# Performance work log

Measured on AMD Instinct MI355X. Metric: run time of the kernel, lower is better.

The kernel has to match this reference:

```python
import jax, jax.numpy as jnp
from jax import lax

D_MODEL = 1024
BATCH = 16
SEQ = 4096
DEPTH = 4

HEAD_DIM = 64
RMS_EPS = 1e-6
A_WIDTH = D_MODEL // 2
A_HEADS = A_WIDTH // HEAD_DIM
DECAY_LORA = 64
AAA_LORA = 64
GATE_LORA = 128
GN_EPS = 64e-5
B_WIDTH = D_MODEL // 2
B_GROUPS = 4
B_GROUP_DIM = B_WIDTH // B_GROUPS
CHUNK = 128
LN_EPS = 1e-5
OFF_K = A_WIDTH
OFF_V = 2 * A_WIDTH
OFF_W = 3 * A_WIDTH
OFF_A = OFF_W + DECAY_LORA
OFF_G = OFF_A + AAA_LORA
A_COLS = OFF_G + GATE_LORA
IN_COLS = A_COLS + 2 * B_WIDTH
Q_HEADS = D_MODEL // HEAD_DIM
KV_HEADS = 4
Q_PER_KV = Q_HEADS // KV_HEADS
WINDOW = 128
ROPE_THETA = 10000.0
QKV_COLS = (Q_HEADS + 2 * KV_HEADS) * HEAD_DIM
D_FF = 2816
N_EVEN = (DEPTH + 1) // 2
N_ODD = DEPTH // 2


def rms_norm(x, gain, eps=RMS_EPS):
    xf = x.astype(jnp.float32)
    y = xf * lax.rsqrt(jnp.mean(xf * xf, axis=-1, keepdims=True) + eps)
    return (y * gain.astype(jnp.float32)).astype(x.dtype)


def layer_norm(x, gain, bias, eps=LN_EPS):
    xf = x.astype(jnp.float32)
    mu = jnp.mean(xf, axis=-1, keepdims=True)
    var = jnp.mean(jnp.square(xf - mu), axis=-1, keepdims=True)
    return ((xf - mu) * lax.rsqrt(var + eps) * gain.astype(jnp.float32) + bias.astype(jnp.float32)).astype(x.dtype)


def swiglu_ffn(x, w_gate, w_up, w_down):
    return (jax.nn.silu(x @ w_gate) * (x @ w_up)) @ w_down


def token_shift(z):
    return jnp.pad(z, ((0, 0), (1, 0), (0, 0)))[:, :-1]


def rope(x, cos, sin):
    x1, x2 = jnp.split(x, 2, axis=-1)
    return jnp.concatenate([x1 * cos - x2 * sin, x2 * cos + x1 * sin], axis=-1).astype(x.dtype)


def rwkv7_scan(r, w, k, v, a, b):
    def step(S, inp):
        r_t, w_t, k_t, v_t, a_t, b_t = inp
        sa = jnp.einsum('bhij,bhj->bhi', S, a_t)
        S = S * w_t[:, :, None, :] + sa[..., None] * b_t[:, :, None, :] + v_t[..., None] * k_t[:, :, None, :]
        return S, jnp.einsum('bhij,bhj->bhi', S, r_t)
    xs = tuple(jnp.moveaxis(t.astype(jnp.float32), 1, 0) for t in (r, w, k, v, a, b))
    bsz, _, heads, dim = r.shape
    s0 = jnp.zeros((bsz, heads, dim, dim), jnp.float32)
    _, y = lax.scan(step, s0, xs)
    return jnp.moveaxis(y, 0, 1)


def rwkv_gmlp_mixer(h, w_in, mu_shift, w0, w_decay_up, a0, w_aaa_up, w_gate_up, k_k, k_a, r_k,
                    gn_gain, gn_bias, sg_ln_gain, sg_ln_bias, w_spatial, b_spatial, w_out):
    bsz, t_len, _ = h.shape
    z = h @ w_in
    z_a, z_b = z[..., :A_COLS], z[..., A_COLS:]

    z_a = z_a + (token_shift(z_a) - z_a) * mu_shift
    r, k, v, xw, xa, xg = jnp.split(z_a, [OFF_K, OFF_V, OFF_W, OFF_A, OFF_G], axis=-1)
    w_log = -jax.nn.softplus(-(w0 + jnp.tanh(xw) @ w_decay_up)) - 0.5
    decay = jnp.exp(-jnp.exp(w_log.astype(jnp.float32)))
    iclr = jax.nn.sigmoid(a0 + xa @ w_aaa_up)
    gate = jax.nn.sigmoid(xg) @ w_gate_up
    heads = lambda t: t.reshape(bsz, t_len, A_HEADS, HEAD_DIM)
    kk = heads(k * k_k).astype(jnp.float32)
    kk = kk / jnp.maximum(jnp.sqrt(jnp.sum(kk * kk, axis=-1, keepdims=True)), 1e-12)
    k = k * (1.0 + (iclr - 1.0) * k_a)
    r_h, k_h, v_h, a_h = heads(r), heads(k), heads(v), heads(iclr)
    y = rwkv7_scan(r_h, heads(decay), k_h, v_h, -kk, kk * a_h.astype(jnp.float32))
    mu = jnp.mean(y, axis=-1, keepdims=True)
    var = jnp.mean(jnp.square(y - mu), axis=-1, keepdims=True)
    y = ((y - mu) * lax.rsqrt(var + GN_EPS)).reshape(bsz, t_len, A_WIDTH)
    y = (y * gn_gain.astype(jnp.float32) + gn_bias.astype(jnp.float32)).astype(h.dtype)
    bonus = (jnp.sum(r_h * k_h * r_k, axis=-1, keepdims=True) * v_h).reshape(bsz, t_len, A_WIDTH)
    y_a = (y + bonus) * gate

    z_b = jax.nn.gelu(z_b, approximate=False)
    u, s = jnp.split(z_b, 2, axis=-1)
    s = layer_norm(s, sg_ln_gain, sg_ln_bias)
    s = s.reshape(bsz, t_len // CHUNK, CHUNK, B_GROUPS, B_GROUP_DIM)
    causal = jnp.tril(jnp.ones((CHUNK, CHUNK), dtype=bool))
    w_s = jnp.where(causal[None], w_spatial, jnp.zeros((), w_spatial.dtype))
    s = jnp.einsum('gts,bcsgd->bctgd', w_s, s) + b_spatial.T[None, None, :, :, None]
    y_b = u * s.reshape(bsz, t_len, B_WIDTH)

    return jnp.concatenate([y_a, y_b], axis=-1) @ w_out


def swa_sink_attention(h, cos, sin, w_qkv, b_qkv, q_norm, k_norm, sinks, w_o, b_o):
    bsz, t_len, _ = h.shape
    nb = t_len // WINDOW
    qkv = h @ w_qkv + b_qkv
    q, k, v = jnp.split(qkv, [Q_HEADS * HEAD_DIM, (Q_HEADS + KV_HEADS) * HEAD_DIM], axis=-1)
    q = rope(rms_norm(q.reshape(bsz, t_len, Q_HEADS, HEAD_DIM), q_norm), cos, sin)
    k = rope(rms_norm(k.reshape(bsz, t_len, KV_HEADS, HEAD_DIM), k_norm), cos, sin)
    v = v.reshape(bsz, t_len, KV_HEADS, HEAD_DIM)

    q_blk = q.reshape(bsz, nb, WINDOW, KV_HEADS, Q_PER_KV, HEAD_DIM).transpose(1, 0, 2, 3, 4, 5)

    def band(t):
        tb = t.reshape(bsz, nb, WINDOW, KV_HEADS, HEAD_DIM)
        prev = jnp.pad(tb, ((0, 0), (1, 0), (0, 0), (0, 0), (0, 0)))[:, :-1]
        return jnp.concatenate([prev, tb], axis=2).transpose(1, 0, 2, 3, 4)

    k_band, v_band = band(k), band(v)
    qi = jnp.arange(WINDOW)[:, None]
    kj = jnp.arange(2 * WINDOW)[None, :]
    dist = qi + WINDOW - kj
    in_window = (dist >= 0) & (dist < WINDOW)
    scale = HEAD_DIM ** -0.5
    sink = sinks.astype(jnp.float32).reshape(KV_HEADS, Q_PER_KV)[None, :, :, None]

    def block(args):
        n, qb, kb, vb = args
        s = jnp.einsum('bqhgd,bkhd->bhgqk', qb, kb, preferred_element_type=jnp.float32) * scale
        valid = in_window & ((n > 0) | (kj >= WINDOW))
        s = jnp.where(valid, s, -jnp.inf)
        m = jnp.maximum(jnp.max(s, axis=-1), sink)
        p = jnp.exp(s - m[..., None])
        denom = jnp.sum(p, axis=-1) + jnp.exp(sink - m)
        o = jnp.einsum('bhgqk,bkhd->bqhgd', p, vb.astype(jnp.float32))
        return (o / denom.transpose(0, 3, 1, 2)[..., None]).astype(qb.dtype)

    o = lax.map(block, (jnp.arange(nb), q_blk, k_band, v_band))
    o = o.transpose(1, 0, 2, 3, 4, 5).reshape(bsz, t_len, Q_HEADS * HEAD_DIM)
    return o @ w_o + b_o


def setup_inputs(seed: int = 0) -> dict:
    key = jax.random.key(seed)
    ks = iter(jax.random.split(key, 40))
    nrm = lambda shape, scale: scale * jax.random.normal(next(ks), shape, jnp.float32)
    d = D_MODEL
    inp = {}
    inp["x"] = nrm((BATCH, SEQ, d), 1.0)
    inp["positions"] = jnp.broadcast_to(jnp.arange(SEQ, dtype=jnp.int32)[None, :], (BATCH, SEQ)).astype(jnp.int32)
    inp["ffn1_norm"] = 1.0 + nrm((DEPTH, d), 0.1)
    inp["ffn1_w_gate"] = nrm((DEPTH, d, D_FF), d ** -0.5)
    inp["ffn1_w_up"] = nrm((DEPTH, d, D_FF), d ** -0.5)
    inp["ffn1_w_down"] = nrm((DEPTH, D_FF, d), D_FF ** -0.5)
    inp["mix_norm"] = 1.0 + nrm((DEPTH, d), 0.1)
    inp["ffn2_norm"] = 1.0 + nrm((DEPTH, d), 0.1)
    inp["ffn2_w_gate"] = nrm((DEPTH, d, D_FF), d ** -0.5)
    inp["ffn2_w_up"] = nrm((DEPTH, d, D_FF), d ** -0.5)
    inp["ffn2_w_down"] = nrm((DEPTH, D_FF, d), D_FF ** -0.5)
    inp["ab_w_in"] = nrm((N_EVEN, d, IN_COLS), d ** -0.5)
    inp["ab_mu_shift"] = jax.random.uniform(next(ks), (N_EVEN, A_COLS), jnp.float32)
    inp["rwkv_w0"] = -2.0 + nrm((N_EVEN, A_WIDTH), 0.7)
    inp["rwkv_w_decay_up"] = nrm((N_EVEN, DECAY_LORA, A_WIDTH), 0.5 * DECAY_LORA ** -0.5)
    inp["rwkv_a0"] = nrm((N_EVEN, A_WIDTH), 0.1)
    inp["rwkv_w_aaa_up"] = nrm((N_EVEN, AAA_LORA, A_WIDTH), 0.5 * AAA_LORA ** -0.5)
    inp["rwkv_w_gate_up"] = nrm((N_EVEN, GATE_LORA, A_WIDTH), GATE_LORA ** -0.5)
    inp["rwkv_k_k"] = 0.85 + nrm((N_EVEN, A_WIDTH), 0.1)
    inp["rwkv_k_a"] = 1.0 + nrm((N_EVEN, A_WIDTH), 0.1)
    inp["rwkv_r_k"] = nrm((N_EVEN, A_HEADS, HEAD_DIM), 0.1)
    inp["rwkv_gn_gain"] = 1.0 + nrm((N_EVEN, A_WIDTH), 0.1)
    inp["rwkv_gn_bias"] = nrm((N_EVEN, A_WIDTH), 0.02)
    inp["sg_ln_gain"] = 1.0 + nrm((N_EVEN, B_WIDTH), 0.1)
    inp["sg_ln_bias"] = nrm((N_EVEN, B_WIDTH), 0.02)
    inp["sg_w_spatial"] = nrm((N_EVEN, B_GROUPS, CHUNK, CHUNK), 0.5 * CHUNK ** -0.5)
    inp["sg_b_spatial"] = 1.0 + nrm((N_EVEN, B_GROUPS, CHUNK), 0.1)
    inp["ab_w_out"] = nrm((N_EVEN, A_WIDTH + B_WIDTH, d), (A_WIDTH + B_WIDTH) ** -0.5)
    inp["attn_w_qkv"] = nrm((N_ODD, d, QKV_COLS), d ** -0.5)
    inp["attn_b_qkv"] = nrm((N_ODD, QKV_COLS), 0.02)
    inp["attn_q_norm"] = 1.0 + nrm((N_ODD, HEAD_DIM), 0.1)
    inp["attn_k_norm"] = 1.0 + nrm((N_ODD, HEAD_DIM), 0.1)
    inp["attn_sinks"] = nrm((N_ODD, Q_HEADS), 1.0)
    inp["attn_w_o"] = nrm((N_ODD, Q_HEADS * HEAD_DIM, d), (Q_HEADS * HEAD_DIM) ** -0.5)
    inp["attn_b_o"] = nrm((N_ODD, d), 0.02)
    return inp


def reference(x, positions, ffn1_norm, ffn1_w_gate, ffn1_w_up, ffn1_w_down, mix_norm,
              ffn2_norm, ffn2_w_gate, ffn2_w_up, ffn2_w_down,
# ... rest of the reference not shown
```

## Files before the change

kernel.hip:

```cpp
#include <hip/hip_runtime.h>
#include <hip/hip_cooperative_groups.h>
#include <cstdio>
#include <cstdint>
#include <cmath>
namespace pg8 {
#define PG8_LAS __attribute__((address_space(3)))
typedef unsigned short bf16_t;
typedef short bf16x8 __attribute__((ext_vector_type(8)));
typedef float f32x4 __attribute__((ext_vector_type(4)));
typedef unsigned u32x4 __attribute__((ext_vector_type(4)));
constexpr int BM = 256, BK = 64, HALF = 128, HTB = HALF * BK * 2  , STAGE_BYTES = 8 * HTB, NXCD = 8, WGM = 8;

__host__ __device__ __forceinline__ int lds_byte(int r, int c) { const int st = (r >> 4) * 2 + (c >> 5), rr = r & 15, cc = c & 31, ob = rr * 64 + cc * 2; return st * 1024 + (ob ^ (((ob >> 9) & 1) << 5)); }
__host__ __device__ __forceinline__ void stage_rc(int b, int& R, int& C) { const int st = b / 1024, sb = b % 1024, swz = sb ^ (((sb >> 9) & 1) << 5); R = (st >> 1) * 16 + swz / 64; C = (st & 1) * 32 + (swz % 64) / 2; }
__host__ __device__ __forceinline__ int perm32(int rho) { const int n = rho >> 4, i = rho & 15; return 8 * (i >> 2) + 4 * n + (i & 3); }

struct Unit { int pm, pn; };
struct Gemm { const bf16_t* A; const bf16_t* Bt; int M, N, K; };

struct StaticOrder {
    int nM, nN, nwg, G, c;
    __host__ __device__ void init(int M, int N, int G_, int c_) { nM = M / BM; nN = N / BM; nwg = nM * nN; G = G_; c = c_; }
    __host__ __device__ bool next(int i, Unit& u) const {
        const long L = (long)i * G + c; if (L >= nwg) return false;
        int wgid = (int)L; { const int q = nwg / NXCD, r = nwg % NXCD, xcd = wgid % NXCD, off = wgid / NXCD; wgid = (xcd < r ? xcd * (q + 1) : r * (q + 1) + (xcd - r) * q) + off; }
        const int nig = WGM * nN, gid = wgid / nig, fm = gid * WGM, gsz = (nM - fm) < WGM ? (nM - fm) : WGM;
        u.pm = fm + ((wgid % nig) % gsz); u.pn = (wgid % nig) / gsz; return true;
    }
    __device__ __forceinline__ void a_ready(const Unit&) const {}
    __device__ __forceinline__ void done(const Unit&) const {}
};
__device__ __forceinline__ unsigned cvt_pk_bf16(float lo, float hi) { unsigned r; asm volatile("v_cvt_pk_bf16_f32 %0, %1, %2" : "=v"(r) : "v"(lo), "v"(hi)); return r; }
typedef float f32x2 __attribute__((ext_vector_type(2)));
__device__ __forceinline__ f32x2 gelu_pk(f32x2 v) {
    const f32x2 av = __builtin_elementwise_abs(v), d = av * 0.2316418882f + 1.0f;
    f32x2 t; t.x = __builtin_amdgcn_rcpf(d.x); t.y = __builtin_amdgcn_rcpf(d.y);
    f32x2 q = t * 0.5307027145f + (-0.7265760135f); q = q * t + 0.7107068705f; q = q * t + (-0.142248368f); q = q * t + 0.127414796f; q = q * t;
    const f32x2 s = (v * v) * (-0.72134752044f);
    f32x2 e; e.x = __builtin_amdgcn_exp2f(s.x); e.y = __builtin_amdgcn_exp2f(s.y);
    const f32x2 m = v * (q * e), r = v - m;
    f32x2 o; o.x = v.x < 0.f ? m.x : r.x; o.y = v.y < 0.f ? m.y : r.y; return o;
}
typedef unsigned u32x2 __attribute__((ext_vector_type(2)));
typedef __bf16 bf16x2_t __attribute__((ext_vector_type(2)));
__device__ __forceinline__ unsigned pk2(float lo, float hi) { f32x2 v = {lo, hi}; bf16x2_t b = __builtin_convertvector(v, bf16x2_t); return __builtin_bit_cast(unsigned, b); }
__device__ __forceinline__ float fast_sigmoid(float x) { return __builtin_amdgcn_rcpf(1.0f + __builtin_amdgcn_exp2f(-1.4426950408889634f * x)); }

__device__ __forceinline__ float row_rs(const float* ss, int r, int fq) { const f32x4 a = *(const f32x4*)(ss + (size_t)r * 16 + 4 * fq);
    float t = (a[0] + a[1]) + (a[2] + a[3]); t += __shfl_xor(t, 16); t += __shfl_xor(t, 32); return __builtin_amdgcn_rsqf(t * (1.0f / 1024.0f) + 1e-6f); }
struct EpiSwiglu {
    static constexpr bool PERM = true, AFTER_DRAIN = false, WIDE = false;
    bf16_t* H; int ldh; const float* ss;
    __device__ __forceinline__ void operator()(const f32x4 (&acc)[2][2][4][2], const Unit& u, int wr, int wc, int fr, int fq) const {
        const int row0 = u.pm * BM + wr * 64 + fr; const int col0 = u.pn * HALF + wc * 32 + 8 * fq;
        float rsv[2][4];
#pragma unroll
        for (int ai = 0; ai < 2; ++ai)
#pragma unroll
            for (int m = 0; m < 4; ++m) rsv[ai][m] = row_rs(ss, row0 + ai * HALF + m * 16, fq);
#pragma unroll
        for (int ai = 0; ai < 2; ++ai)
#pragma unroll
            for (int m = 0; m < 4; ++m) { const int r = row0 + ai * HALF + m * 16; const float rs = rsv[ai][m], rs2 = rs * rs, nl = -1.4426950408889634f * rs;
                unsigned w[4];
#pragma unroll
                for (int n = 0; n < 2; ++n) { const f32x4 g = acc[ai][0][m][n], gu = g * acc[ai][1][m][n] * rs2, ge = g * nl; float hv[4];
#pragma unroll
                    for (int e = 0; e < 4; ++e) hv[e] = gu[e] * __builtin_amdgcn_rcpf(1.0f + __builtin_amdgcn_exp2f(ge[e]));
                    w[2 * n] = pk2(hv[0], hv[1]); w[2 * n + 1] = pk2(hv[2], hv[3]); }
                *(u32x4*)(H + (size_t)r * ldh + col0) = (u32x4){w[0], w[1], w[2], w[3]}; }
    }
};
struct EpiResid {
    static constexpr bool PERM = true, AFTER_DRAIN = false, WIDE = true;
    bf16_t* hi; const bf16_t* lo_in; bf16_t* lo_out;
    float* fout;
    float* ssn; const float* bias; float scale;
    __device__ __forceinline__ void operator()(const f32x4 (&acc)[2][2][4][2], const Unit& u, int wr, int wc, int fr, int fq) const {
        const int row0 = u.pm * BM + wr * 64 + fr; const int col0 = u.pn * BM + wc * 64 + 8 * fq;
        float sacc[2][4];
#pragma unroll
        for (int ai = 0; ai < 2; ++ai)
#pragma unroll
            for (int m = 0; m < 4; ++m) sacc[ai][m] = 0.f;
#pragma unroll
        for (int b = 0; b < 3; ++b) {
            u32x4 rh[6], rl[6];
#pragma unroll
            for (int k = 0; k < 6; ++k) { const int gi = 6 * b + k; if (gi >= 16) break; const int ai = gi >> 3, m = (gi >> 1) & 3, bj = gi & 1;
                const size_t c = (size_t)(row0 + ai * HALF + m * 16) * 1024 + col0 + bj * 32; rh[k] = *(const u32x4*)(hi + c); rl[k] = *(const u32x4*)(lo_in + c); }
#pragma unroll
            for (int k = 0; k < 6; ++k) { const int gi = 6 * b + k; if (gi >= 16) break; const int ai = gi >> 3, m = (gi >> 1) & 3, bj = gi & 1;
                const size_t c = (size_t)(row0 + ai * HALF + m * 16) * 1024 + col0 + bj * 32; const u32x4 h = rh[k], l = rl[k];
                const f32x4 b0 = {__uint_as_float(h.x << 16) + __uint_as_float(l.x << 16), __uint_as_float(h.x & 0xffff0000u) + __uint_as_float(l.x & 0xffff0000u),
                                  __uint_as_float(h.y << 16) + __uint_as_float(l.y << 16), __uint_as_float(h.y & 0xffff0000u) + __uint_as_float(l.y & 0xffff0000u)};
                const f32x4 b1 = {__uint_as_float(h.z << 16) + __uint_as_float(l.z << 16), __uint_as_float(h.z & 0xffff0000u) + __uint_as_float(l.z & 0xffff0000u),
                                  __uint_as_float(h.w << 16) + __uint_as_float(l.w << 16), __uint_as_float(h.w & 0xffff0000u) + __uint_as_float(l.w & 0xffff0000u)};
                f32x4 v0 = b0 + acc[ai][bj][m][0] * scale, v1 = b1 + acc[ai][bj][m][1] * scale;
                if (bias) { v0 += *(const f32x4*)(bias + col0 + bj * 32); v1 += *(const f32x4*)(bias + col0 + bj * 32 + 4); }
                if (fout) { *(f32x4*)(fout + c) = v0; *(f32x4*)(fout + c + 4) = v1; }
                else { const unsigned h0 = pk2(v0[0], v0[1]), h1 = pk2(v0[2], v0[3]), h2 = pk2(v1[0], v1[1]), h3 = pk2(v1[2], v1[3]);
                    const unsigned l0 = pk2(v0[0] - __uint_as_float(h0 << 16), v0[1] - __uint_as_float(h0 & 0xffff0000u)), l1 = pk2(v0[2] - __uint_as_float(h1 << 16), v0[3] - __uint_as_float(h1 & 0xffff0000u)),
                                   l2 = pk2(v1[0] - __uint_as_float(h2 << 16), v1[1] - __uint_as_float(h2 & 0xffff0000u)), l3 = pk2(v1[2] - __uint_as_float(h3 << 16), v1[3] - __uint_as_float(h3 & 0xffff0000u));
                    *(u32x4*)(hi + c) = (u32x4){h0, h1, h2, h3}; *(u32x4*)(lo_out + c) = (u32x4){l0, l1, l2, l3}; }
                sacc[ai][m] += ((v0[0] * v0[0] + v0[1] * v0[1]) + (v0[2] * v0[2] + v0[3] * v0[3])) + ((v1[0] * v1[0] + v1[1] * v1[1]) + (v1[2] * v1[2] + v1[3] * v1[3])); }
        }
#pragma unroll
        for (int ai = 0; ai < 2; ++ai)
#pragma unroll
            for (int m = 0; m < 4; ++m) { float s = sacc[ai][m]; s += __shfl_xor(s, 16); s += __shfl_xor(s, 32);
                if (fq == 0) ssn[(size_t)(row0 + ai * HALF + m * 16) * 16 + u.pn * 4 + wc] = s; }
    }
};
struct EpiBf {
    static constexpr bool PERM = true, AFTER_DRAIN = false, WIDE = true;
    bf16_t* O; int ldc; const float* ss; const float* bias; int mode;
    __device__ __forceinline__ void operator()(const f32x4 (&acc)[2][2][4][2], const Unit& u, int wr, int wc, int fr, int fq) const {
        const int row0 = u.pm * BM + wr * 64 + fr; const int col0 = u.pn * BM + wc * 64 + 8 * fq;
        const int seg = (mode == 1) ? (u.pn >> 1) : 3;
        f32x4 bv[2][2];
#pragma unroll
        for (int bj = 0; bj < 2; ++bj)
#pragma unroll
            for (int n = 0; n < 2; ++n) bv[bj][n] = bias ? *(const f32x4*)(bias + col0 + bj * 32 + 4 * n) : (f32x4){0.f, 0.f, 0.f, 0.f};
        float rsv[2][4];
#pragma unroll
        for (int ai = 0; ai < 2; ++ai)
#pragma unroll
            for (int m = 0; m < 4; ++m) rsv[ai][m] = ss ? row_rs(ss, row0 + ai * HALF + m * 16, fq) : 1.0f;
#pragma unroll
        for (int ai = 0; ai < 2; ++ai)
#pragma unroll
            for (int m = 0; m < 4; ++m) { const int r = row0 + ai * HALF + m * 16; const float rs = rsv[ai][m];
                bf16_t* rowp = O + (size_t)r * ldc + col0;
#pragma unroll
                for (int bj = 0; bj < 2; ++bj) { f32x4 v0 = acc[ai][bj][m][0] * rs + bv[bj][0], v1 = acc[ai][bj][m][1] * rs + bv[bj][1];
                    if (seg < 2) { const float sc = (seg == 0) ? 0.60653065971263342f : 1.0f;
#pragma unroll
                        for (int e = 0; e < 4; ++e) { v0[e] = sc * fast_sigmoid(v0[e]); v1[e] = sc * fast_sigmoid(v1[e]); } }
                    *(u32x4*)(rowp + bj * 32) = (u32x4){pk2(v0[0], v0[1]), pk2(v0[2], v0[3]), pk2(v1[0], v1[1]), pk2(v1[2], v1[3])}; } }
    }
};

template <class Epi, class Sched, bool ALIGN_EPI = false, bool SP2 = false>
__device__ __forceinline__ void gemm_phase(PG8_LAS unsigned char* lds, const Gemm g, const Sched& S, const Epi& E, const int tid_) {
    const int tid = tid_, wid = __builtin_amdgcn_readfirstlane(tid >> 6), lane = tid & 63, wr = wid >> 2, wc = wid & 3, fr = lane & 15, fq = lane >> 4;
    const int K = g.K, nt = K / BK;
    unsigned voffA[2], voffB[2];
#pragma unroll
    for (int i = 0; i < 2; ++i) { int R, C; stage_rc(tid * 16 + i * 8192, R, C); const int Rb = Epi::WIDE ? (64 * (R >> 5) + (Epi::PERM ? perm32(R & 31) : (R & 31))) : (Epi::PERM ? ((R & ~31) + perm32(R & 31)) : R);
        voffA[i] = (unsigned)(R * K + C) * 2u; voffB[i] = (unsigned)(Rb * K + C) * 2u; }
    const size_t kstep = (size_t)(BK * 2);
    const size_t hstep = (size_t)HALF * K * 2;
    const size_t tstep = 2 * hstep;
    const size_t hstepB = Epi::WIDE ? (size_t)32 * K * 2 : hstep;
    const unsigned ldsw = (unsigned)wid * 1024u;
    const int aoff = lds_byte(wr * 64 + fr, fq * 8), boff = lds_byte(wc * 32 + fr, fq * 8);
#define PG8_SA(b, h) (((b) * 2 + (h)) * HTB)
#define PG8_SB(b, h) ((4 + (b) * 2 + (h)) * HTB)
#define PG8_STAGE(bufoff, gbase, voff) do { _Pragma("unroll") for (int _i = 0; _i < 2; ++_i) \
        __builtin_amdgcn_global_load_lds((const unsigned*)((const char*)(gbase) + (voff)[_i]), (PG8_LAS unsigned*)(lds + (bufoff) + ldsw + _i * 8192), 16, 0, 0); } while (0)
#define PG8_LDA(dst, b, h) do { _Pragma("unroll") for (int m = 0; m < 4; ++m) _Pragma("unroll") for (int k = 0; k < 2; ++k) dst[m][k] = *(const PG8_LAS bf16x8*)(lds + PG8_SA(b, h) + aoff + m * 2048 + k * 1024); } while (0)
#define PG8_LDB(dst, b, h) do { _Pragma("unroll") for (int n = 0; n < 2; ++n) _Pragma("unroll") for (int k = 0; k < 2; ++k) dst[n][k] = *(const PG8_LAS bf16x8*)(lds + PG8_SB(b, h) + boff + n * 2048 + k * 1024); } while (0)
#define PG8_MMA(ai, bj, At, Bt) do { __builtin_amdgcn_s_setprio(1); _Pragma("unroll") for (int m = 0; m < 4; ++m) _Pragma("unroll") for (int n = 0; n < 2; ++n) _Pragma("unroll") for (int k = 0; k < 2; ++k) \
        acc[ai][bj][m][n] = __builtin_amdgcn_mfma_f32_16x16x32_bf16(Bt[n][k], At[m][k], acc[ai][bj][m][n], 0, 0, 0); __builtin_amdgcn_s_setprio(0); } while (0)
#define PG8_WAIT_V(n) asm volatile("s_waitcnt vmcnt(" #n ")" ::: "memory")
#define PG8_WAIT_L(n) asm volatile("s_waitcnt lgkmcnt(" #n ")" ::: "memory")
#define PG8_BAR __builtin_amdgcn_s_barrier()
#define PG8_SCHED __builtin_amdgcn_sched_barrier(0)
    Unit cur, nxt; int ui = 0;
    if (!S.next(0, cur)) return;
    f32x4 acc[2][2][4][2];
#pragma unroll
    for (int a = 0; a < 2; ++a)
#pragma unroll
        for (int b = 0; b < 2; ++b)
#pragma unroll
            for (int m = 0; m < 4; ++m)
#pragma unroll
                for (int n = 0; n < 2; ++n) acc[a][b][m][n] = (f32x4){0.f, 0.f, 0.f, 0.f};
    bf16x8 At[4][2], B0[2][2], B1[2][2];
    const char* cA = (const char*)g.A + (size_t)cur.pm * tstep; const char* cB = (const char*)g.Bt + (size_t)cur.pn * tstep;
    S.a_ready(cur);
    if constexpr (SP2) {
        PG8_STAGE(PG8_SB(0, 0), cB, voffB); PG8_STAGE(PG8_SB(0, 1), cB + hstepB, voffB); PG8_STAGE(PG8_SA(0, 0), cA, voffA); PG8_STAGE(PG8_SA(0, 1), cA + hstep, voffA);
        if (wr == 1) PG8_BAR;
        PG8_WAIT_V(2); PG8_BAR;
        PG8_STAGE(PG8_SB(1, 0), cB + kstep, voffB); PG8_STAGE(PG8_SA(1, 0), cA + kstep, voffA); PG8_STAGE(PG8_SB(1, 1), cB + hstepB + kstep, voffB);
        PG8_WAIT_V(6); PG8_BAR;
    } else {
        PG8_STAGE(PG8_SB(0, 0), cB, voffB); PG8_STAGE(PG8_SA(0, 0), cA, voffA); PG8_STAGE(PG8_SB(0, 1), cB + hstepB, voffB); PG8_STAGE(PG8_SA(0, 1), cA + hstep, voffA);
        if (wr == 1) PG8_BAR;
        PG8_WAIT_V(4); PG8_BAR;
        PG8_STAGE(PG8_SB(1, 0), cB + kstep, voffB); PG8_STAGE(PG8_SA(1, 0), cA + kstep, voffA); PG8_STAGE(PG8_SB(1, 1), cB + hstepB + kstep, voffB);
        PG8_WAIT_V(6); PG8_BAR;
    }
    for (;;) {
        const bool has_next = S.next(ui + 1, nxt);
        const char* nA = has_next ? (const char*)g.A + (size_t)nxt.pm * tstep : cA; const char* nB = has_next ? (const char*)g.Bt + (size_t)nxt.pn * tstep : cB;
        for (int t = 0; t < nt; t += 2) {
            const bool last = (t == nt - 2);
            const char* a1 = cA + (size_t)(t + 1) * kstep;
            const char* a2 = last ? nA : cA + (size_t)(t + 2) * kstep; const char* b2 = last ? nB : cB + (size_t)(t + 2) * kstep;
            const char* a3 = a2 + kstep; const char* b3 = b2 + kstep;
            if (last && has_next) S.a_ready(nxt);
            if constexpr (SP2) {
            PG8_LDB(B0, 0, 0); PG8_LDB(B1, 0, 1); PG8_SCHED; PG8_LDA(At, 0, 0); PG8_STAGE(PG8_SA(1, 1), a1 + hstep, voffA);
            PG8_WAIT_V(8); PG8_WAIT_L(0); PG8_BAR; PG8_MMA(0, 0, At, B0); PG8_MMA(0, 1, At, B1); PG8_BAR; PG8_SCHED;
            PG8_LDA(At, 0, 1); PG8_STAGE(PG8_SB(0, 0), b2, voffB); PG8_STAGE(PG8_SB(0, 1), b2 + hstepB, voffB); PG8_STAGE(PG8_SA(0, 0), a2, voffA);
            PG8_WAIT_V(8); PG8_WAIT_L(0); PG8_BAR; PG8_MMA(1, 0, At, B0); PG8_MMA(1, 1, At, B1); PG8_BAR; PG8_SCHED;
            PG8_LDB(B0, 1, 0); PG8_LDB(B1, 1, 1); PG8_SCHED; PG8_LDA(At, 1, 0); PG8_STAGE(PG8_SA(0, 1), a2 + hstep, voffA);
            PG8_WAIT_V(8); PG8_WAIT_L(0); PG8_BAR; PG8_MMA(0, 0, At, B0); PG8_MMA(0, 1, At, B1); PG8_BAR; PG8_SCHED;
            PG8_LDA(At, 1, 1); PG8_STAGE(PG8_SB(1, 0), b3, voffB); PG8_STAGE(PG8_SB(1, 1), b3 + hstepB, voffB); PG8_STAGE(PG8_SA(1, 0), a3, voffA);
            PG8_WAIT_V(8); PG8_WAIT_L(0); PG8_BAR; PG8_MMA(1, 0, At, B0); PG8_MMA(1, 1, At, B1); PG8_BAR; PG8_SCHED;
            } else {
            PG8_LDB(B0, 0, 0); PG8_SCHED; PG8_LDA(At, 0, 0); PG8_STAGE(PG8_SA(1, 1), a1 + hstep, voffA);
            PG8_WAIT_L(8); PG8_BAR; PG8_WAIT_L(0); PG8_MMA(0, 0, At, B0); PG8_BAR; PG8_SCHED;
            PG8_LDB(B1, 0, 1); PG8_STAGE(PG8_SB(0, 0), b2, voffB);
            PG8_BAR; PG8_WAIT_L(0); PG8_MMA(0, 1, At, B1); PG8_BAR;
            PG8_LDA(At, 0, 1); PG8_STAGE(PG8_SA(0, 0), a2, voffA);
            PG8_BAR; PG8_WAIT_L(0); PG8_MMA(1, 0, At, B0); PG8_BAR; PG8_SCHED;
            PG8_STAGE(PG8_SB(0, 1), b2 + hstepB, voffB);
            PG8_WAIT_V(6); PG8_BAR; PG8_MMA(1, 1, At, B1); PG8_BAR;
            PG8_LDB(B0, 1, 0); PG8_SCHED; PG8_LDA(At, 1, 0); PG8_STAGE(PG8_SA(0, 1), a2 + hstep, voffA);
            PG8_WAIT_L(8); PG8_BAR; PG8_WAIT_L(0); PG8_MMA(0, 0, At, B0); PG8_BAR; PG8_SCHED;
            PG8_LDB(B1, 1, 1); PG8_STAGE(PG8_SB(1, 0), b3, voffB);
            PG8_BAR; PG8_WAIT_L(0); PG8_MMA(0, 1, At, B1); PG8_BAR;
            PG8_LDA(At, 1, 1); PG8_STAGE(PG8_SA(1, 0), a3, voffA);
            PG8_BAR; PG8_WAIT_L(0); PG8_MMA(1, 0, At, B0); PG8_BAR; PG8_SCHED;
            PG8_STAGE(PG8_SB(1, 1), b3 + hstepB, voffB);
            PG8_WAIT_V(6); PG8_BAR; PG8_MMA(1, 1, At, B1); PG8_BAR;
            }
        }
        if constexpr (ALIGN_EPI) { if (wr == 0) PG8_BAR; }
        if constexpr (!Epi::AFTER_DRAIN) { E(acc, cur, wr, wc, fr, fq); S.done(cur); }
        if (!has_next) break;
#pragma unroll
        for (int a = 0; a < 2; ++a)
#pragma unroll
            for (int b = 0; b < 2; ++b)
#pragma unroll
                for (int m = 0; m < 4; ++m)
#pragma unroll
                    for (int n = 0; n < 2; ++n) acc[a][b][m][n] = (f32x4){0.f, 0.f, 0.f, 0.f};
        cur = nxt; cA = nA; cB = nB; ++ui;
        if constexpr (ALIGN_EPI) { if (wr == 1) PG8_BAR; }
    }
    PG8_WAIT_V(0);
    if constexpr (!ALIGN_EPI) { if (wr == 0) PG8_BAR; }
    PG8_BAR;
    if constexpr (Epi::AFTER_DRAIN) { E.fused(acc, cur, wr, wc, fr, fq, lds, wid, lane); S.done(cur); }
#undef PG8_SA
#undef PG8_SB
#undef PG8_STAGE
#undef PG8_LDA
#undef PG8_LDB
#undef PG8_MMA
#undef PG8_WAIT_V
#undef PG8_WAIT_L
#undef PG8_BAR
#undef PG8_SCHED
}
}
namespace cg = cooperative_groups;
// ... 400 lines not shown
                    if (dk < 0 || dk > 8) continue;
#pragma unroll
                    for (int reg = 0; reg < 4; ++reg) { float sv = sc[rt][kt][reg];
                        if (dk == 0) sv = (4 * l4 + reg > l15) ? sv : -INFINITY;
                        if (dk == 8) sv = (4 * l4 + reg <= l15) ? sv : -INFINITY;
                        if (n == 0) sv = (i0 + 16 * kt + 4 * l4 + reg >= 128) ? sv : -INFINITY;
                        sc[rt][kt][reg] = sv; mx = fmaxf(mx, sv); } }
                mx = fmaxf(mx, __shfl_xor(mx, 16)); mx = fmaxf(mx, __shfl_xor(mx, 32)); mx = fmaxf(mx, sink);
                const float mneg = -mx * 1.4426950408889634f; float sum = 0.f;
#pragma unroll
                for (int kt = 0; kt < 10; ++kt) { const int dk = kt - rt;
                    if (dk < 0 || dk > 8) { sc[rt][kt] = (f32x4){0.f, 0.f, 0.f, 0.f}; continue; }
#pragma unroll
                    for (int reg = 0; reg < 4; ++reg) { const float p = __builtin_amdgcn_exp2f(fmaf(sc[rt][kt][reg], 1.4426950408889634f, mneg)); sc[rt][kt][reg] = p; sum += p; } }
                sum += __shfl_xor(sum, 16); sum += __shfl_xor(sum, 32);
                sum += __builtin_amdgcn_exp2f(fmaf(sink, 1.4426950408889634f, mneg));
                const float rden = __builtin_amdgcn_rcpf(sum);
                f32x4 o[4];
#pragma unroll
                for (int dt = 0; dt < 4; ++dt) o[dt] = (f32x4){0.f, 0.f, 0.f, 0.f};
#pragma unroll
                for (int ks = 0; ks < 5; ++ks) { const f32x4 pa = sc[rt][2 * ks], pb = sc[rt][2 * ks + 1];
                    const bf16x8 pf = __builtin_bit_cast(bf16x8, (u32x4){pk2(pa[0], pa[1]), pk2(pa[2], pa[3]), pk2(pb[0], pb[1]), pk2(pb[2], pb[3])});
#pragma unroll
                    for (int dt = 0; dt < 4; ++dt) { const LAS bf16_t* vp = Vt + (16 * dt + l15) * 264 + i0 + 32 * ks + 4 * l4;
                        const u32x2 v0 = *(const LAS u32x2*)(vp), v1 = *(const LAS u32x2*)(vp + 16);
                        const bf16x8 vf = __builtin_bit_cast(bf16x8, (u32x4){v0.x, v0.y, v1.x, v1.y});
                        o[dt] = __builtin_amdgcn_mfma_f32_16x16x32_bf16(vf, pf, o[dt], 0, 0, 0); } }
                { const size_t mq = m0 + i0 + 16 * rt + l15;
#pragma unroll
                  for (int dt = 0; dt < 4; ++dt) *(u32x2*)(Y + mq * D + qh * 64 + 16 * dt + 4 * l4) = (u32x2){pk2(o[dt][0] * rden, o[dt][1] * rden), pk2(o[dt][2] * rden, o[dt][3] * rden)}; }
            }
        }
    }
}

#define XB_TMO      128
#define XB_XCNT(j)  (256  + 64 * (j))
#define XB_XSUB(j)  (1280 + 64 * (j))
#define XB_XGEN(j)  (2304 + 64 * (j))
#define XB_TOP      3328
#define XB_TOPGEN   3392
#define XCD_BAR_WORDS 3456
#define XB_SPIN_CAP (1u << 18)

__device__ __forceinline__ unsigned xb_ld(unsigned* p)              { return __hip_atomic_load(p, __ATOMIC_RELAXED, __HIP_MEMORY_SCOPE_AGENT); }
__device__ __forceinline__ unsigned xb_add(unsigned* p, unsigned v) { return __hip_atomic_fetch_add(p, v, __ATOMIC_RELAXED, __HIP_MEMORY_SCOPE_AGENT); }
__device__ __forceinline__ unsigned xb_xcc_id() { return (unsigned)__builtin_amdgcn_s_getreg((3 << 11) | 20) & 0xFu; }
#define XB_SPIN(cond, bar) do { unsigned _sp = 0; while (cond) { __builtin_amdgcn_s_sleep(1); \
    if ((++_sp & 255u) == 0u) { if (xb_ld(&(bar)[XB_TMO])) break; if (_sp > XB_SPIN_CAP) { atomicAdd(&(bar)[XB_TMO], 1u); break; } } } } while (0)

struct XcdBarrier {
    unsigned* bar; unsigned x;
    volatile LAS unsigned* st;
};

__device__ __forceinline__ XcdBarrier xcd_barrier_post(unsigned* bar, volatile LAS unsigned* st) {
    XcdBarrier b; b.bar = bar; b.x = xb_xcc_id(); b.st = st;
    if (threadIdx.x == 0) (void)xb_add(&bar[XB_XCNT(b.x)], 1u);
    return b;
}
__device__ __forceinline__ void xcd_barrier_complete(unsigned* bar, unsigned x, unsigned& nloc, unsigned& nx) {
    const unsigned G = gridDim.x * gridDim.y * gridDim.z;
    unsigned sum, cnt, mine, sp = 0u;
    for (;;) {
        sum = 0u; cnt = 0u; mine = 0u;
#pragma unroll
        for (unsigned j = 0; j < 16; ++j) { const unsigned c = xb_ld(&bar[XB_XCNT(j)]); sum += c; cnt += (c > 0u) ? 1u : 0u; mine = (j == x) ? c : mine; }
        if (sum == G) break;
        __builtin_amdgcn_s_sleep(1);
        if ((++sp & 255u) == 0u) { if (xb_ld(&bar[XB_TMO])) break; if (sp > XB_SPIN_CAP) { atomicAdd(&bar[XB_TMO], 1u); break; } }
    }
    nloc = mine > 0u ? mine : 1u; nx = cnt > 0u ? cnt : 1u;
}

__device__ __forceinline__ void xcd_barrier(const XcdBarrier& b) {
    asm volatile("s_waitcnt vmcnt(0)" ::: "memory");
    __syncthreads();
    if (threadIdx.x == 0) {
        unsigned* bar = b.bar;
        __builtin_amdgcn_s_waitcnt(0);
        unsigned nloc = b.st[0], nx = b.st[1];
        if (nloc == 0u) { xcd_barrier_complete(bar, b.x, nloc, nx); b.st[0] = nloc; b.st[1] = nx; }
        const unsigned old = xb_add(&bar[XB_XSUB(b.x)], 1u);
        const unsigned gen = old / nloc;
        if (old + 1u == (gen + 1u) * nloc) {
            __builtin_amdgcn_fence(__ATOMIC_RELEASE, "agent");
            asm volatile("s_waitcnt vmcnt(0)" ::: "memory");
            const unsigned og = xb_add(&bar[XB_TOP], 1u);
            const unsigned tg = og / nx;
            if (og + 1u == (tg + 1u) * nx) xb_add(&bar[XB_TOPGEN], 1u);
            else XB_SPIN(xb_ld(&bar[XB_TOPGEN]) == tg, bar);
            __builtin_amdgcn_fence(__ATOMIC_ACQUIRE, "agent");
            xb_add(&bar[XB_XGEN(b.x)], 1u);
            asm volatile("s_waitcnt vmcnt(0)" ::: "memory");
        } else {
            XB_SPIN(xb_ld(&bar[XB_XGEN(b.x)]) == gen, bar);
            __builtin_amdgcn_fence(__ATOMIC_ACQUIRE, "agent");
            asm volatile("s_waitcnt vmcnt(0)" ::: "memory");
        }
    }
    __syncthreads();
}
#ifndef PROBE_KIND
#define PROBE_KIND -1
#endif
#if PROBE_KIND == 6
constexpr int NE = 11, NO = 7; __device__ const signed char EVEN_K[NE] = {1, 2, 3, 4, 5, 6, 6, 7, 8, 1, 2}, EVEN_S[NE] = {0, 0, 0, 0, 0, 0, 0, 0, 0, 1, 1}, ODD_K[NO] = {1, 2, 3, 9, 8, 1, 2}, ODD_S[NO] = {0, 0, 0, 0, 0, 1, 1};
#elif PROBE_KIND == 7
constexpr int NE = 11, NO = 7; __device__ const signed char EVEN_K[NE] = {1, 2, 3, 4, 5, 6, 7, 7, 8, 1, 2}, EVEN_S[NE] = {0, 0, 0, 0, 0, 0, 0, 0, 0, 1, 1}, ODD_K[NO] = {1, 2, 3, 9, 8, 1, 2}, ODD_S[NO] = {0, 0, 0, 0, 0, 1, 1};
#elif PROBE_KIND == 9
constexpr int NE = 10, NO = 8; __device__ const signed char EVEN_K[NE] = {1, 2, 3, 4, 5, 6, 7, 8, 1, 2}, EVEN_S[NE] = {0, 0, 0, 0, 0, 0, 0, 0, 1, 1}, ODD_K[NO] = {1, 2, 3, 9, 9, 8, 1, 2}, ODD_S[NO] = {0, 0, 0, 0, 0, 0, 1, 1};
#elif PROBE_KIND == 1
constexpr int NE = 12, NO = 9; __device__ const signed char EVEN_K[NE] = {1, 1, 2, 3, 4, 5, 6, 7, 8, 1, 1, 2}, EVEN_S[NE] = {0, 0, 0, 0, 0, 0, 0, 0, 0, 1, 1, 1}, ODD_K[NO] = {1, 1, 2, 3, 9, 8, 1, 1, 2}, ODD_S[NO] = {0, 0, 0, 0, 0, 0, 1, 1, 1};
#elif PROBE_KIND == 3
constexpr int NE = 12, NO = 8; __device__ const signed char EVEN_K[NE] = {1, 2, 3, 3, 4, 5, 5, 6, 7, 8, 1, 2}, EVEN_S[NE] = {0, 0, 0, 0, 0, 0, 0, 0, 0, 0, 1, 1}, ODD_K[NO] = {1, 2, 3, 3, 9, 8, 1, 2}, ODD_S[NO] = {0, 0, 0, 0, 0, 0, 1, 1};
#else
constexpr int NE = 10, NO = 7; __device__ const signed char EVEN_K[NE] = {1, 2, 3, 4, 5, 6, 7, 8, 1, 2}, EVEN_S[NE] = {0, 0, 0, 0, 0, 0, 0, 0, 1, 1}, ODD_K[NO] = {1, 2, 3, 9, 8, 1, 2}, ODD_S[NO] = {0, 0, 0, 0, 0, 1, 1};
#endif
constexpr int N_PHASES = 1 + 2 * (NE + NO);
__global__ void __launch_bounds__(512) mega_fwd(Args a_) {
    extern __shared__ __attribute__((aligned(16))) unsigned char lds_raw[];
    cg::grid_group grid = cg::this_grid();
    const int ph_lo = a_.ph_lo, ph_hi = a_.ph_hi;
    volatile LAS unsigned* MISC = (volatile LAS unsigned*)((LAS unsigned char*)lds_raw + 131072 + 320);
    if (threadIdx.x < 32) MISC[threadIdx.x] = 0u;
    __syncthreads();
    XcdBarrier xbar; xbar.bar = (unsigned*)a_.ws; xbar.x = 0; xbar.st = nullptr;
    if (ph_hi - ph_lo > 1) xbar = xcd_barrier_post((unsigned*)a_.ws, MISC + 8);
    for (int ph = ph_lo; ph < ph_hi; ++ph) {
        int koff = 0, bid = blockIdx.x, nblk = gridDim.x, tid_ = threadIdx.x; asm volatile("" : "+s"(koff), "+s"(bid), "+s"(nblk), "+v"(tid_));
        LAS unsigned char* lds = (LAS unsigned char*)lds_raw + koff;
        const KAS Args& a = *kargs(koff);
        unsigned char* ws = a.ws;
        float* ssb = (float*)(ws + WS_SS);
        bf16_t* XB = (bf16_t*)(ws + WS_XB); bf16_t* HZ = (bf16_t*)(ws + WS_HZ); bf16_t* YB = (bf16_t*)(ws + WS_Y);
        int kind = 0, l = 0, second = 0;
        if (ph > 0) { const int p = ph - 1, pair = p / (NE + NO), q = p % (NE + NO);
            if (q < NE) { l = 2 * pair; kind = EVEN_K[q]; second = EVEN_S[q]; }
            else { l = 2 * pair + 1; kind = ODD_K[q - NE]; second = ODD_S[q - NE]; } }
        const int i = l >> 1, odd = l & 1, f = 2 * l + second;
#ifndef PHM
#define PHM 0x3ff
#endif
        if (kind == 0) { if (PHM & 1) prologue(a, lds, tid_, bid, nblk); }
        else if (kind == 1 && (PHM & 2)) {
            pg8::Gemm g{XB, (const bf16_t*)(ws + WS_W + (size_t)f * FFN_STRIDE), M, 2 * FF, D}; pg8::StaticOrder S; S.init(M, 2 * FF, nblk, bid);
            pg8::EpiSwiglu E{HZ, FF, ssb};
            pg8::gemm_phase<pg8::EpiSwiglu, pg8::StaticOrder, true, true>(lds, g, S, E, tid_);
        } else if ((kind == 2 || kind == 8) && (PHM & 4)) {
            pg8::Gemm g; const float* bias = nullptr; float scale = 1.0f; float* ssn;
            if (kind == 2) { g = pg8::Gemm{HZ, (const bf16_t*)(ws + WS_W + (size_t)f * FFN_STRIDE + WD_OFF), M, D, FF}; scale = 0.5f; ssn = ssb; }
            else { g = pg8::Gemm{YB, (const bf16_t*)(odd ? ws + WS_WODD + i * ODD_STRIDE + WO_OFF : ws + WS_WMIX + i * EVEN_STRIDE + WOUT_OFF), M, D, D}; if (odd) bias = a.bo + i * D; ssn = ssb; }
            const bool last = (kind == 2 && l == 3 && second), prelast = (kind == 8 && l == 3);
            bf16_t* xl = (bf16_t*)((unsigned char*)a.out + OUT_XL); bf16_t* xl2 = (bf16_t*)(ws + WS_LO);
            pg8::StaticOrder S; S.init(M, D, nblk, bid);
            pg8::EpiResid E{XB, last ? xl2 : xl, prelast ? xl2 : xl, last ? a.out : nullptr, ssn, bias, scale};
            pg8::gemm_phase<pg8::EpiResid, pg8::StaticOrder, false, true>(lds, g, S, E, tid_);
        } else if ((kind == 3 || kind == 5) && (PHM & 8)) {
            pg8::Gemm g; pg8::EpiBf E;
            if (kind == 3 && !odd) { g = pg8::Gemm{XB, (const bf16_t*)(ws + WS_WMIX + i * EVEN_STRIDE), M, ZC, D}; E = pg8::EpiBf{HZ, ZC, ssb, nullptr, 0}; }
            else if (kind == 3) { g = pg8::Gemm{XB, (const bf16_t*)(ws + WS_WODD + i * ODD_STRIDE), M, QKVC, D}; E = pg8::EpiBf{HZ, QKVC, ssb, a.bqkv + i * QKVC, 0}; }
            else { g = pg8::Gemm{(const bf16_t*)((unsigned char*)a.out + OUT_LA), (const bf16_t*)(ws + WS_WMIX + i * EVEN_STRIDE + WLORA_OFF), M, LOC, LAC}; E = pg8::EpiBf{(bf16_t*)(ws + WS_LO), LOC, nullptr, (const float*)(ws + WS_LB) + i * LOC, 1}; }
            pg8::StaticOrder S; S.init(M, g.N, nblk, bid);
            pg8::gemm_phase<pg8::EpiBf, pg8::StaticOrder, true, true>(lds, g, S, E, tid_);
        } else if (kind == 4 && (PHM & 16)) el_phase(a, i, tid_, bid, nblk);
        else if (kind == 6 && (PHM & 32)) scan_phase(a, lds, i, tid_, bid, nblk);
        else if (kind == 7 && (PHM & 64)) post_phase(a, lds, i, tid_, bid, nblk);
        else if (kind == 9 && (PHM & 128)) attn_phase(a, lds, i, tid_, bid, nblk);
#ifndef PROBE_SYNC
#define PROBE_SYNC 1
#endif
#ifndef PROBE_PRO2
#define PROBE_PRO2 0
#endif
        if (PROBE_PRO2 && ph == 0) { grid.sync(); prologue(a, lds, tid_, bid, nblk); }
        if (ph + 1 < ph_hi) { if (ph_hi < 0) grid.sync(); else xcd_barrier(xbar); }
    }
}

#ifndef MK_MULTI
#define MK_MULTI 0
#endif
extern "C" void kernel_launch(void* const* d_in, const int* in_sizes, int n_in, void* d_out, int out_size, void* d_ws, size_t ws_size, hipStream_t stream) {
    static int grid = 0;
    if (grid == 0) {
        if (n_in != 35 || in_sizes[0] != M * D || out_size != M * D || ws_size < WS_END) { fprintf(stderr, "kernel_launch: unexpected shapes (n_in %d, in0 %d, out %d, ws %zu); nothing launched\n", n_in, n_in > 0 ? in_sizes[0] : -1, out_size, ws_size); grid = -1; return; }
        int dev = 0, cus = 0, per_cu = 0;
        hipGetDevice(&dev); hipDeviceGetAttribute(&cus, hipDeviceAttributeMultiprocessorCount, dev);
        if (hipFuncSetAttribute((const void*)mega_fwd, hipFuncAttributeMaxDynamicSharedMemorySize, LDS_BYTES) != hipSuccess) { fprintf(stderr, "kernel_launch: hipFuncSetAttribute failed\n"); grid = -1; return; }
        if (hipOccupancyMaxActiveBlocksPerMultiprocessor(&per_cu, (const void*)mega_fwd, 512, LDS_BYTES) != hipSuccess || per_cu < 1) { fprintf(stderr, "kernel_launch: occupancy query says %d\n", per_cu); per_cu = 1; }
        (void)hipGetLastError();
        grid = cus * per_cu;
        if (grid > 256) grid = 256;
    }
    if (grid < 0) return;
    Args a{};
    const float** fp = (const float**)&a.f1n;
    a.x = (const float*)d_in[0]; a.pos = (const int*)d_in[1];
    for (int k = 2; k < 35; ++k) fp[k - 2] = (const float*)d_in[k];
    a.out = (float*)d_out; a.ws = (unsigned char*)d_ws;
    for (int d = 0; d < 32; ++d) a.inv_freq[d] = (float)pow(10000.0, -(double)(2 * d) / 64.0);
#if MK_MULTI
    for (int ph = 0; ph < N_PHASES; ++ph) { a.ph_lo = ph; a.ph_hi = ph + 1; hipLaunchKernelGGL(mega_fwd, dim3(grid), dim3(512), LDS_BYTES, stream, a); }
#else
    a.ph_lo = 0; a.ph_hi = N_PHASES;
    if (hipMemsetAsync(d_ws, 0, 16384, stream) != hipSuccess) { fprintf(stderr, "kernel_launch: memset of the barrier words failed\n"); return; }
    void* args[] = {&a};
    hipError_t e = hipLaunchCooperativeKernel((const void*)mega_fwd, dim3(grid), dim3(512), args, LDS_BYTES, stream);
    if (e != hipSuccess) fprintf(stderr, "cooperative launch failed: %s (grid %d)\n", hipGetErrorString(e), grid);
#endif
}
```

Before: 13.10 ms.

## Read fp32 input directly in first residual epilogue and restructure resid epilogue loop

The first FFN down-projection's residual epilogue now reads the original fp32 input x directly instead of the hi/lo bf16 split copy, presumably so the prologue no longer has to produce that split first. The epilogue loop is reorganised into four quarter passes that reduce and write each row's sum of squares immediately, and the bias is loaded once up front. The inter-phase barrier now uses a full grid sync after the first phase and the XCD barrier after that, which may be needed for the new cross-block dependency on the prologue's outputs.

```diff
diff --git a/kernel.hip b/kernel.hip
--- a/kernel.hip
+++ b/kernel.hip
@@ -73,43 +73,45 @@
 };
 struct EpiResid {
     static constexpr bool PERM = true, AFTER_DRAIN = false, WIDE = true;
+    const float* xin;
     bf16_t* hi; const bf16_t* lo_in; bf16_t* lo_out;
     float* fout;
     float* ssn; const float* bias; float scale;
     __device__ __forceinline__ void operator()(const f32x4 (&acc)[2][2][4][2], const Unit& u, int wr, int wc, int fr, int fq) const {
         const int row0 = u.pm * BM + wr * 64 + fr; const int col0 = u.pn * BM + wc * 64 + 8 * fq;
-        float sacc[2][4];
-#pragma unroll
-        for (int ai = 0; ai < 2; ++ai)
-#pragma unroll
-            for (int m = 0; m < 4; ++m) sacc[ai][m] = 0.f;
-#pragma unroll
-        for (int b = 0; b < 3; ++b) {
-            u32x4 rh[6], rl[6];
-#pragma unroll
-            for (int k = 0; k < 6; ++k) { const int gi = 6 * b + k; if (gi >= 16) break; const int ai = gi >> 3, m = (gi >> 1) & 3, bj = gi & 1;
-                const size_t c = (size_t)(row0 + ai * HALF + m * 16) * 1024 + col0 + bj * 32; rh[k] = *(const u32x4*)(hi + c); rl[k] = *(const u32x4*)(lo_in + c); }
-#pragma unroll
-            for (int k = 0; k < 6; ++k) { const int gi = 6 * b + k; if (gi >= 16) break; const int ai = gi >> 3, m = (gi >> 1) & 3, bj = gi & 1;
-                const size_t c = (size_t)(row0 + ai * HALF + m * 16) * 1024 + col0 + bj * 32; const u32x4 h = rh[k], l = rl[k];
-                const f32x4 b0 = {__uint_as_float(h.x << 16) + __uint_as_float(l.x << 16), __uint_as_float(h.x & 0xffff0000u) + __uint_as_float(l.x & 0xffff0000u),
-                                  __uint_as_float(h.y << 16) + __uint_as_float(l.y << 16), __uint_as_float(h.y & 0xffff0000u) + __uint_as_float(l.y & 0xffff0000u)};
-                const f32x4 b1 = {__uint_as_float(h.z << 16) + __uint_as_float(l.z << 16), __uint_as_float(h.z & 0xffff0000u) + __uint_as_float(l.z & 0xffff0000u),
-                                  __uint_as_float(h.w << 16) + __uint_as_float(l.w << 16), __uint_as_float(h.w & 0xffff0000u) + __uint_as_float(l.w & 0xffff0000u)};
-                f32x4 v0 = b0 + acc[ai][bj][m][0] * scale, v1 = b1 + acc[ai][bj][m][1] * scale;
-                if (bias) { v0 += *(const f32x4*)(bias + col0 + bj * 32); v1 += *(const f32x4*)(bias + col0 + bj * 32 + 4); }
-                if (fout) { *(f32x4*)(fout + c) = v0; *(f32x4*)(fout + c + 4) = v1; }
-                else { const unsigned h0 = pk2(v0[0], v0[1]), h1 = pk2(v0[2], v0[3]), h2 = pk2(v1[0], v1[1]), h3 = pk2(v1[2], v1[3]);
-                    const unsigned l0 = pk2(v0[0] - __uint_as_float(h0 << 16), v0[1] - __uint_as_float(h0 & 0xffff0000u)), l1 = pk2(v0[2] - __uint_as_float(h1 << 16), v0[3] - __uint_as_float(h1 & 0xffff0000u)),
-                                   l2 = pk2(v1[0] - __uint_as_float(h2 << 16), v1[1] - __uint_as_float(h2 & 0xffff0000u)), l3 = pk2(v1[2] - __uint_as_float(h3 << 16), v1[3] - __uint_as_float(h3 & 0xffff0000u));
-                    *(u32x4*)(hi + c) = (u32x4){h0, h1, h2, h3}; *(u32x4*)(lo_out + c) = (u32x4){l0, l1, l2, l3}; }
-                sacc[ai][m] += ((v0[0] * v0[0] + v0[1] * v0[1]) + (v0[2] * v0[2] + v0[3] * v0[3])) + ((v1[0] * v1[0] + v1[1] * v1[1]) + (v1[2] * v1[2] + v1[3] * v1[3])); }
+        f32x4 bv[2][2];
+#pragma unroll
+        for (int bj = 0; bj < 2; ++bj)
+#pragma unroll
+            for (int n = 0; n < 2; ++n) bv[bj][n] = bias ? *(const f32x4*)(bias + col0 + bj * 32 + 4 * n) : (f32x4){0.f, 0.f, 0.f, 0.f};
+#pragma unroll
+        for (int q = 0; q < 4; ++q) { const int ai = q >> 1, mh = (q & 1) * 2;
+            u32x4 rh[2][2], rl[2][2];
+#pragma unroll
+            for (int m = 0; m < 2; ++m)
+#pragma unroll
+                for (int bj = 0; bj < 2; ++bj) { const size_t c = (size_t)(row0 + ai * HALF + (mh + m) * 16) * 1024 + col0 + bj * 32;
+                    if (xin) { rh[m][bj] = __builtin_bit_cast(u32x4, *(const f32x4*)(xin + c)); rl[m][bj] = __builtin_bit_cast(u32x4, *(const f32x4*)(xin + c + 4)); }
+                    else { rh[m][bj] = *(const u32x4*)(hi + c); rl[m][bj] = *(const u32x4*)(lo_in + c); } }
+#pragma unroll
+            for (int m = 0; m < 2; ++m) { const int r = row0 + ai * HALF + (mh + m) * 16; float s = 0.f;
+#pragma unroll
+                for (int bj = 0; bj < 2; ++bj) { const size_t c = (size_t)r * 1024 + col0 + bj * 32; const u32x4 h = rh[m][bj], l = rl[m][bj]; f32x4 b0, b1;
+                    if (xin) { b0 = __builtin_bit_cast(f32x4, h); b1 = __builtin_bit_cast(f32x4, l); }
+                    else { b0 = (f32x4){__uint_as_float(h.x << 16) + __uint_as_float(l.x << 16), __uint_as_float(h.x & 0xffff0000u) + __uint_as_float(l.x & 0xffff0000u),
+                                        __uint_as_float(h.y << 16) + __uint_as_float(l.y << 16), __uint_as_float(h.y & 0xffff0000u) + __uint_as_float(l.y & 0xffff0000u)};
+                           b1 = (f32x4){__uint_as_float(h.z << 16) + __uint_as_float(l.z << 16), __uint_as_float(h.z & 0xffff0000u) + __uint_as_float(l.z & 0xffff0000u),
+                                        __uint_as_float(h.w << 16) + __uint_as_float(l.w << 16), __uint_as_float(h.w & 0xffff0000u) + __uint_as_float(l.w & 0xffff0000u)}; }
+                    const f32x4 v0 = b0 + acc[ai][bj][mh + m][0] * scale + bv[bj][0], v1 = b1 + acc[ai][bj][mh + m][1] * scale + bv[bj][1];
+                    if (fout) { *(f32x4*)(fout + c) = v0; *(f32x4*)(fout + c + 4) = v1; }
+                    else { const unsigned h0 = pk2(v0[0], v0[1]), h1 = pk2(v0[2], v0[3]), h2 = pk2(v1[0], v1[1]), h3 = pk2(v1[2], v1[3]);
+                        const unsigned l0 = pk2(v0[0] - __uint_as_float(h0 << 16), v0[1] - __uint_as_float(h0 & 0xffff0000u)), l1 = pk2(v0[2] - __uint_as_float(h1 << 16), v0[3] - __uint_as_float(h1 & 0xffff0000u)),
+                                       l2 = pk2(v1[0] - __uint_as_float(h2 << 16), v1[1] - __uint_as_float(h2 & 0xffff0000u)), l3 = pk2(v1[2] - __uint_as_float(h3 << 16), v1[3] - __uint_as_float(h3 & 0xffff0000u));
+                        *(u32x4*)(hi + c) = (u32x4){h0, h1, h2, h3}; *(u32x4*)(lo_out + c) = (u32x4){l0, l1, l2, l3}; }
+                    s += ((v0[0] * v0[0] + v0[1] * v0[1]) + (v0[2] * v0[2] + v0[3] * v0[3])) + ((v1[0] * v1[0] + v1[1] * v1[1]) + (v1[2] * v1[2] + v1[3] * v1[3])); }
+                s += __shfl_xor(s, 16); s += __shfl_xor(s, 32);
+                if (fq == 0) ssn[(size_t)r * 16 + u.pn * 4 + wc] = s; }
         }
-#pragma unroll
-        for (int ai = 0; ai < 2; ++ai)
-#pragma unroll
-            for (int m = 0; m < 4; ++m) { float s = sacc[ai][m]; s += __shfl_xor(s, 16); s += __shfl_xor(s, 32);
-                if (fq == 0) ssn[(size_t)(row0 + ai * HALF + m * 16) * 16 + u.pn * 4 + wc] = s; }
     }
 };
 struct EpiBf {
@@ -816,10 +818,10 @@
             pg8::Gemm g; const float* bias = nullptr; float scale = 1.0f; float* ssn;
             if (kind == 2) { g = pg8::Gemm{HZ, (const bf16_t*)(ws + WS_W + (size_t)f * FFN_STRIDE + WD_OFF), M, D, FF}; scale = 0.5f; ssn = ssb; }
             else { g = pg8::Gemm{YB, (const bf16_t*)(odd ? ws + WS_WODD + i * ODD_STRIDE + WO_OFF : ws + WS_WMIX + i * EVEN_STRIDE + WOUT_OFF), M, D, D}; if (odd) bias = a.bo + i * D; ssn = ssb; }
-            const bool last = (kind == 2 && l == 3 && second), prelast = (kind == 8 && l == 3);
+            const bool first = (kind == 2 && l == 0 && !second), last = (kind == 2 && l == 3 && second), prelast = (kind == 8 && l == 3);
             bf16_t* xl = (bf16_t*)((unsigned char*)a.out + OUT_XL); bf16_t* xl2 = (bf16_t*)(ws + WS_LO);
             pg8::StaticOrder S; S.init(M, D, nblk, bid);
-            pg8::EpiResid E{XB, last ? xl2 : xl, prelast ? xl2 : xl, last ? a.out : nullptr, ssn, bias, scale};
+            pg8::EpiResid E{first ? a.x : nullptr, XB, last ? xl2 : xl, prelast ? xl2 : xl, last ? a.out : nullptr, ssn, bias, scale};
             pg8::gemm_phase<pg8::EpiResid, pg8::StaticOrder, false, true>(lds, g, S, E, tid_);
         } else if ((kind == 3 || kind == 5) && (PHM & 8)) {
             pg8::Gemm g; pg8::EpiBf E;
@@ -839,7 +841,7 @@
 #define PROBE_PRO2 0
 #endif
         if (PROBE_PRO2 && ph == 0) { grid.sync(); prologue(a, lds, tid_, bid, nblk); }
-        if (ph + 1 < ph_hi) { if (ph_hi < 0) grid.sync(); else xcd_barrier(xbar); }
+        if (ph + 1 < ph_hi) { if (ph == ph_lo) grid.sync(); else xcd_barrier(xbar); }
     }
 }
 
```

Measured after the change: 13.10 ms. Within noise of the previous version (-0.0%).
